# Performance work log

Hardware: AMD Instinct MI355X
Metric: run time of the kernel (lower is better)

Reference implementation:

```python
"""Hybrid diffusion / flow-matching backbone layer over latent tokens with a context prefix.

Each layer runs two token mixers as parallel head groups (Hymba-style) on the same
adaLN-modulated RMSNorm input:
  * differential attention (Diff-Transformer): 8 heads, two softmax maps per head,
    weights = softmax(q1 k1^T) - lambda * softmax(q2 k2^T), per-head RMSNorm, * (1 - lambda_init)
  * multi-head latent attention (DeepSeek-V3): 8 heads, low-rank q and kv compression,
    decoupled rotary key shared across heads
Both are fed by ONE combined input projection and merged by concatenation into ONE output
projection. The channel mixer is a gated MLP whose gate branch passes a centred depthwise
convolution (width 3) before SiLU. Latent positions use 2-D axial rotary embeddings
(row = t // GRID_W, col = t % GRID_W); context tokens carry no position. Context tokens
share all layer weights, are modulated by c_ctx, and read only context tokens; latent
queries attend in one softmax to all context keys plus all latent keys (bidirectional).

Inputs:  x (BATCH, SEQ, D_MODEL), c (BATCH, D_MODEL), ctx (BATCH, CTX_LEN, D_MODEL), c_ctx (D_MODEL,),
         per-layer parameters stacked on a leading DEPTH axis.
Output:  latent stream (BATCH, SEQ, D_MODEL) after the final RMSNorm.
"""
import math
import jax, jax.numpy as jnp
from jax import lax

D_MODEL = 2048
BATCH = 4
SEQ = 2048
DEPTH = 1

CTX_LEN = 256
GRID_W = 64

HEAD_DIM = 128
DA_HEADS = 8
DA_HALF = HEAD_DIM // 2
MLA_HEADS = 8
MLA_NOPE = 128
MLA_ROPE = 64
MLA_V = 128
Q_RANK = 384
KV_RANK = 256
ROPE_DIM = 64
ROPE_BASE = 10000.0
D_FF = 5632
CONV_W = 3
N_MOD = 6
EPS = 1e-6
Q_BLOCK = 128

DA_WIDTH = DA_HEADS * HEAD_DIM
MLA_WIDTH = MLA_HEADS * MLA_V
MIX_WIDTH = DA_WIDTH + MLA_WIDTH
MLA_QK = MLA_NOPE + MLA_ROPE
IN_WIDTH = 3 * DA_WIDTH + Q_RANK + KV_RANK + MLA_ROPE
DA_SCALE = 1.0 / math.sqrt(DA_HALF)
MLA_SCALE = 1.0 / math.sqrt(MLA_QK)


def _rmsnorm(x, w):
    xf = x.astype(jnp.float32)
    y = xf * lax.rsqrt(jnp.mean(xf * xf, axis=-1, keepdims=True) + EPS)
    return y.astype(x.dtype) * w


def _modulate(h, shift, scale):
    return h * (1.0 + scale) + shift


def _axial_rope_tables(n_tokens):
    rows = n_tokens // GRID_W
    row = jnp.broadcast_to(jnp.arange(rows)[:, None], (rows, GRID_W)).reshape(-1).astype(jnp.float32)
    col = jnp.broadcast_to(jnp.arange(GRID_W)[None, :], (rows, GRID_W)).reshape(-1).astype(jnp.float32)
    nf = ROPE_DIM // 4
    inv = ROPE_BASE ** (-jnp.arange(nf, dtype=jnp.float32) / nf)
    ang_r = row[:, None] * inv
    ang_c = col[:, None] * inv
    return (jnp.cos(ang_r), jnp.sin(ang_r), jnp.cos(ang_c), jnp.sin(ang_c))


def _rot(x, cos, sin):
    cos = cos.astype(x.dtype)
    sin = sin.astype(x.dtype)
    x1, x2 = jnp.split(x, 2, axis=-1)
    return jnp.concatenate([x1 * cos - x2 * sin, x2 * cos + x1 * sin], axis=-1)


def _axial_rope(x, tabs):
    cos_r, sin_r, cos_c, sin_c = tabs
    xr, xc = jnp.split(x, 2, axis=-1)
    return jnp.concatenate([_rot(xr, cos_r, sin_r), _rot(xc, cos_c, sin_c)], axis=-1)


def _mixer_inputs(h, tabs, w_in, q_norm_w, kv_norm_w, w_uq, w_ukv):
    """Combined input projection partitioned among the head groups; tabs=None for context."""
    B, T, _ = h.shape
    p = h @ w_in
    o1, o2, o3 = DA_WIDTH, 2 * DA_WIDTH, 3 * DA_WIDTH
    o4 = o3 + Q_RANK
    o5 = o4 + KV_RANK

    def heads(a, n):
        return a.reshape(B, T, n, -1).transpose(0, 2, 1, 3)

    q_da = heads(p[..., :o1], DA_HEADS)
    k_da = heads(p[..., o1:o2], DA_HEADS)
    v_da = heads(p[..., o2:o3], DA_HEADS)
    c_q = _rmsnorm(p[..., o3:o4], q_norm_w)
    c_kv = _rmsnorm(p[..., o4:o5], kv_norm_w)
    k_rope = p[..., o5:][:, None]
    q_mla = heads(c_q @ w_uq, MLA_HEADS)
    kv = heads(c_kv @ w_ukv, MLA_HEADS)
    q_nope, q_rope = q_mla[..., :MLA_NOPE], q_mla[..., MLA_NOPE:]
    k_nope, v_mla = kv[..., :MLA_NOPE], kv[..., MLA_NOPE:]
    if tabs is not None:
        q_da = jnp.concatenate([_axial_rope(q_da[..., :DA_HALF], tabs), _axial_rope(q_da[..., DA_HALF:], tabs)], -1)
        k_da = jnp.concatenate([_axial_rope(k_da[..., :DA_HALF], tabs), _axial_rope(k_da[..., DA_HALF:], tabs)], -1)
        q_rope = _axial_rope(q_rope, tabs)
        k_rope = _axial_rope(k_rope, tabs)
    q_mla = jnp.concatenate([q_nope, q_rope], axis=-1)
    k_mla = jnp.concatenate([k_nope, jnp.broadcast_to(k_rope, (B, MLA_HEADS, T, MLA_ROPE))], axis=-1)
    return q_da, k_da, v_da, q_mla, k_mla, v_mla


def _diff_attend(q, k, v, lam):
    q1, q2 = jnp.split(q, 2, axis=-1)
    k1, k2 = jnp.split(k, 2, axis=-1)
    s1 = jnp.einsum('bhqd,bhkd->bhqk', q1, k1).astype(jnp.float32) * DA_SCALE
    s2 = jnp.einsum('bhqd,bhkd->bhqk', q2, k2).astype(jnp.float32) * DA_SCALE
    w = jax.nn.softmax(s1, axis=-1) - lam * jax.nn.softmax(s2, axis=-1)
    return jnp.einsum('bhqk,bhkd->bhqd', w.astype(v.dtype), v)


def _softmax_attend(q, k, v, scale):
    s = jnp.einsum('bhqd,bhkd->bhqk', q, k).astype(jnp.float32) * scale
    p = jax.nn.softmax(s, axis=-1)
    return jnp.einsum('bhqk,bhkd->bhqd', p.astype(v.dtype), v)


def _sweep(block_fn, q):
    """Apply block_fn to consecutive 128-query blocks of q (B, H, S, d)."""
    B, H, S, d = q.shape
    nb = S // Q_BLOCK
    qb = q.reshape(B, H, nb, Q_BLOCK, d).transpose(2, 0, 1, 3, 4)
    out = lax.map(block_fn, qb)
    return out.transpose(1, 2, 0, 3, 4).reshape(B, H, S, out.shape[-1])


def _merge_heads(o_da, o_mla, subln_w, lambda_init):
    o_da = _rmsnorm(o_da, subln_w) * (1.0 - lambda_init)
    B, _, T, _ = o_da.shape
    o_da = o_da.transpose(0, 2, 1, 3).reshape(B, T, DA_WIDTH)
    o_mla = o_mla.transpose(0, 2, 1, 3).reshape(B, T, MLA_WIDTH)
    return jnp.concatenate([o_da, o_mla], axis=-1)


def _conv_ffn(h, w_up, conv_w, conv_b, w_down):
    g, u = jnp.split(h @ w_up, 2, axis=-1)
    T = g.shape[1]
    pad = CONV_W // 2
    gp = jnp.pad(g, ((0, 0), (pad, pad), (0, 0)))
    g = sum(gp[:, j:j + T] * conv_w[j] for j in range(CONV_W)) + conv_b
    return (jax.nn.silu(g) * u) @ w_down


def setup_inputs(seed: int = 0) -> dict:
    key = jax.random.key(seed)
    ks = jax.random.split(key, 24)
    f32 = jnp.float32

    def nrm(k, shape, fan_in, gain=1.0):
        return (gain * fan_in ** -0.5) * jax.random.normal(k, shape, f32)

    def gain(k, shape):
        return 1.0 + 0.05 * jax.random.normal(k, shape, f32)

    L = DEPTH
    return {
        "x": jax.random.normal(ks[0], (BATCH, SEQ, D_MODEL), f32),
        "c": jax.random.normal(ks[1], (BATCH, D_MODEL), f32),
        "ctx": jax.random.normal(ks[2], (BATCH, CTX_LEN, D_MODEL), f32),
        "c_ctx": jax.random.normal(ks[3], (D_MODEL,), f32),
        "w_ada": nrm(ks[4], (L, D_MODEL, N_MOD * D_MODEL), D_MODEL, 0.5),
        "b_ada": 0.02 * jax.random.normal(ks[5], (L, N_MOD * D_MODEL), f32),
        "norm1_w": gain(ks[6], (L, D_MODEL)),
        "w_in": nrm(ks[7], (L, D_MODEL, IN_WIDTH), D_MODEL),
        "q_norm_w": gain(ks[8], (L, Q_RANK)),
        "kv_norm_w": gain(ks[9], (L, KV_RANK)),
        "w_uq": nrm(ks[10], (L, Q_RANK, MLA_HEADS * MLA_QK), Q_RANK),
        "w_ukv": nrm(ks[11], (L, KV_RANK, MLA_HEADS * (MLA_NOPE + MLA_V)), KV_RANK),
        "lambda_q1": 0.1 * jax.random.normal(ks[12], (L, DA_HALF), f32),
        "lambda_k1": 0.1 * jax.random.normal(ks[13], (L, DA_HALF), f32),
        "lambda_q2": 0.1 * jax.random.normal(ks[14], (L, DA_HALF), f32),
        "lambda_k2": 0.1 * jax.random.normal(ks[15], (L, DA_HALF), f32),
        "subln_w": gain(ks[16], (L, HEAD_DIM)),
        "w_o": nrm(ks[17], (L, MIX_WIDTH, D_MODEL), MIX_WIDTH),
        "norm2_w": gain(ks[18], (L, D_MODEL)),
        "w_up": nrm(ks[19], (L, D_MODEL, 2 * D_FF), D_MODEL),
        "conv_w": nrm(ks[20], (L, CONV_W, D_FF), CONV_W),
        "conv_b": 0.02 * jax.random.normal(ks[21], (L, D_FF), f32),
        "w_down": nrm(ks[22], (L, D_FF, D_MODEL), D_FF),
        "final_w": gain(ks[23], (D_MODEL,)),
    }


def reference(x, c, ctx, c_ctx, w_ada, b_ada, norm1_w, w_in, q_norm_w, kv_norm_w, w_uq, w_ukv,
              lambda_q1, lambda_k1, lambda_q2, lambda_k2, subln_w, w_o, norm2_w, w_up,
              conv_w, conv_b, w_down, final_w):
    B, S, D = x.shape
    tabs = _axial_rope_tables(S)
    xc = jnp.broadcast_to(ctx, ctx.shape)
    sc_ = jax.nn.silu(c)
    scc = jax.nn.silu(c_ctx)
    for l in range(DEPTH):
        mod_x = (sc_ @ w_ada[l] + b_ada[l])[:, None, :]
        mod_c = (scc @ w_ada[l] + b_ada[l])[None, None, :]
        sh1, s1, g1, sh2, s2, g2 = jnp.split(mod_x, N_MOD, axis=-1)
        sh1c, s1c, g1c, sh2c, s2c, g2c = jnp.split(mod_c, N_MOD, axis=-1)
        lambda_init = 0.8 - 0.6 * math.exp(-0.3 * l)
        lam = (jnp.exp(jnp.sum(lambda_q1[l].astype(jnp.float32) * lambda_k1[l].astype(jnp.float32)))
               - jnp.exp(jnp.sum(lambda_q2[l].astype(jnp.float32) * lambda_k2[l].astype(jnp.float32)))
               + lambda_init)
        proj = (w_in[l], q_norm_w[l], kv_norm_w[l], w_uq[l], w_ukv[l])

        h = _modulate(_rmsnorm(x, norm1_w[l]), sh1, s1)
        hc = _modulate(_rmsnorm(xc, norm1_w[l]), sh1c, s1c)
        q_da, k_da, v_da, q_mla, k_mla, v_mla = _mixer_inputs(h, tabs, *proj)
        qc_da, kc_da, vc_da, qc_mla, kc_mla, vc_mla = _mixer_inputs(hc, None, *proj)
        k_da_all = jnp.concatenate([kc_da, k_da], axis=2)
        v_da_all = jnp.concatenate([vc_da, v_da], axis=2)
        k_mla_all = jnp.concatenate([kc_mla, k_mla], axis=2)
        v_mla_all = jnp.concatenate([vc_mla, v_mla], axis=2)
        o_da = _sweep(lambda qb: _diff_attend(qb, k_da_all, v_da_all, lam), q_da)
        o_mla = _sweep(lambda qb: _softmax_attend(qb, k_mla_all, v_mla_all, MLA_SCALE), q_mla)
        x = x + g1 * (_merge_heads(o_da, o_mla, subln_w[l], lambda_init) @ w_o[l])

        h2 = _modulate(_rmsnorm(x, norm2_w[l]), sh2, s2)
        x = x + g2 * _conv_ffn(h2, w_up[l], conv_w[l], conv_b[l], w_down[l])

        if l < DEPTH - 1:
            oc_da = _diff_attend(qc_da, kc_da, vc_da, lam)
            oc_mla = _softmax_attend(qc_mla, kc_mla, vc_mla, MLA_SCALE)
            xc = xc + g1c * (_merge_heads(oc_da, oc_mla, subln_w[l], lambda_init) @ w_o[l])
            hc2 = _modulate(_rmsnorm(xc, norm2_w[l]), sh2c, s2c)
            xc = xc + g2c * _conv_ffn(hc2, w_up[l], conv_w[l], conv_b[l], w_down[l])
    return _rmsnorm(x, final_w)
```

## Files before the change

### kernel.hip

```cpp
#include <hip/hip_runtime.h>
#include <hip/hip_cooperative_groups.h>
#include <cstdio>
#include <cstdint>
namespace cg = cooperative_groups;

#define LAS __attribute__((address_space(3)))
#define DI __device__ __forceinline__
typedef unsigned short bf16_t;
typedef short bf16x8 __attribute__((ext_vector_type(8)));
typedef short s16x4 __attribute__((ext_vector_type(4)));
typedef float f32x2 __attribute__((ext_vector_type(2)));
typedef float f32x4 __attribute__((ext_vector_type(4)));
typedef float f32x16 __attribute__((ext_vector_type(16)));
typedef unsigned u32x4 __attribute__((ext_vector_type(4)));
typedef unsigned u32x2 __attribute__((ext_vector_type(2)));
typedef __bf16 bf2_t __attribute__((ext_vector_type(2)));

constexpr int DM = 2048, NBATCH = 4, SEQ = 2048, CTXL = 256, NKEY = SEQ + CTXL;
constexpr int ML = NBATCH * SEQ, MC = NBATCH * CTXL, MT = ML + MC;
constexpr int INW = 3776, INWP = 3840, QRANK = 384, KVRANK = 256, DFF = 5632, NMODC = 6 * DM;
constexpr float EPS = 1e-6f;
constexpr size_t MiB = 1024 * 1024;
constexpr size_t WS_WIN = 0, WS_WUQ = 15 * MiB, WS_WUKV = 17 * MiB, WS_WO = 18 * MiB, WS_WUP = 26 * MiB, WS_WDN = 70 * MiB;
constexpr size_t WS_SMALL = 92 * MiB, WS_MOD = WS_SMALL, WS_ROPE = WS_SMALL + 256 * 1024, WS_SSQ = WS_SMALL + 512 * 1024;
constexpr size_t SSQ_BYTES = (size_t)(ML + MT) * 4;
constexpr size_t WS_BAR = WS_SSQ + 72 * 1024;
constexpr size_t WS_X1 = 93 * MiB, WS_H = 157 * MiB, WS_O1 = WS_H, WS_T = 193 * MiB;
constexpr size_t WS_QDA = WS_T, WS_KDA = WS_T + 16 * MiB, WS_VDA = WS_T + 34 * MiB, WS_CQ = WS_T + 52 * MiB, WS_CKV = WS_T + 58 * MiB,
                 WS_KR = WS_T + 63 * MiB, WS_QMLA = WS_T + 65 * MiB, WS_KVM = WS_T + 89 * MiB, WS_MRG = WS_T + 125 * MiB;
constexpr size_t WS_G = WS_T, WS_U = WS_T + 88 * MiB, WS_END = WS_T + 176 * MiB;
constexpr int LDS_MAIN = 131072, LDS_BYTES = LDS_MAIN + 64;
#ifndef PROBE_DUP
#define PROBE_DUP -1
#endif

DI unsigned pk2(float lo, float hi) { f32x2 v = {lo, hi}; bf2_t b = __builtin_convertvector(v, bf2_t); return __builtin_bit_cast(unsigned, b); }
DI float bflo(unsigned u) { return __builtin_bit_cast(float, u << 16); }
DI float bfhi(unsigned u) { return __builtin_bit_cast(float, u & 0xffff0000u); }
DI float wave_sum(float v) {
#pragma unroll
    for (int o = 1; o < 64; o <<= 1) v += __shfl_xor(v, o);
    return v;
}

namespace pg8 {
constexpr int BM = 256, BK = 64, HALF = 128, HTB = HALF * BK * 2, STAGE_BYTES = 8 * HTB, NXCD = 8, WGM = 8;
DI int lds_byte(int r, int c) { const int st = (r >> 4) * 2 + (c >> 5), rr = r & 15, cc = c & 31, ob = rr * 64 + cc * 2; return st * 1024 + (ob ^ (((ob >> 9) & 1) << 5)); }
DI void stage_rc(int b, int& R, int& C) { const int st = b / 1024, sb = b % 1024, swz = sb ^ (((sb >> 9) & 1) << 5); R = (st >> 1) * 16 + swz / 64; C = (st & 1) * 32 + (swz % 64) / 2; }
DI int perm32(int rho) { const int n = rho >> 4, i = rho & 15; return 8 * (i >> 2) + 4 * n + (i & 3); }
struct Unit { int pm, pn; };
struct Gemm { const bf16_t* A; const bf16_t* Bt; int M, N, K; };
struct StaticOrder {
    int nM, nN, nwg, G, c;
    DI void init(int M, int N, int G_, int c_) { nM = M / BM; nN = N / BM; nwg = nM * nN; G = G_; c = c_; }
    DI bool next(int i, Unit& u) const {
        const long L = (long)i * G + c; if (L >= nwg) return false;
        int wgid = (int)L; { const int q = nwg / NXCD, r = nwg % NXCD, xcd = wgid % NXCD, off = wgid / NXCD; wgid = (xcd < r ? xcd * (q + 1) : r * (q + 1) + (xcd - r) * q) + off; }
        const int nig = WGM * nN, gid = wgid / nig, fm = gid * WGM, gsz = (nM - fm) < WGM ? (nM - fm) : WGM;
        u.pm = fm + ((wgid % nig) % gsz); u.pn = (wgid % nig) / gsz; return true;
    }
};

template <class Epi, class Sched, bool ALIGN_EPI>
DI void gemm_phase(LAS unsigned char* lds, const Gemm g, const Sched& S, const Epi& E) {
    const int tid = threadIdx.x, wid = __builtin_amdgcn_readfirstlane(tid >> 6), lane = tid & 63, wr = wid >> 2, wc = wid & 3, fr = lane & 15, fq = lane >> 4;
    const int K = g.K, nt = K / BK;
    unsigned voffA[2], voffB[2];
#pragma unroll
    for (int i = 0; i < 2; ++i) { int R, C; stage_rc(tid * 16 + i * 8192, R, C); const int Rb = Epi::PERM ? ((R & ~31) + perm32(R & 31)) : R;
        voffA[i] = (unsigned)(R * K + C) * 2u; voffB[i] = (unsigned)(Rb * K + C) * 2u; }
    const size_t kstep = (size_t)(BK * 2);
    const size_t hstep = (size_t)HALF * K * 2;
    const size_t tstep = 2 * hstep;
    const unsigned ldsw = (unsigned)wid * 1024u;
    const int aoff = lds_byte(wr * 64 + fr, fq * 8), boff = lds_byte(wc * 32 + fr, fq * 8);
#define PG8_SA(b, h) (((b) * 2 + (h)) * HTB)
#define PG8_SB(b, h) ((4 + (b) * 2 + (h)) * HTB)
#define PG8_STAGE(bufoff, gbase, voff) do { _Pragma("unroll") for (int _i = 0; _i < 2; ++_i) \
        __builtin_amdgcn_global_load_lds((const unsigned*)((const char*)(gbase) + (voff)[_i]), (LAS unsigned*)(lds + (bufoff) + ldsw + _i * 8192), 16, 0, 0); } while (0)
#define PG8_LDA(dst, b, h) do { _Pragma("unroll") for (int m = 0; m < 4; ++m) _Pragma("unroll") for (int k = 0; k < 2; ++k) dst[m][k] = *(const LAS bf16x8*)(lds + PG8_SA(b, h) + aoff + m * 2048 + k * 1024); } while (0)
#define PG8_LDB(dst, b, h) do { _Pragma("unroll") for (int n = 0; n < 2; ++n) _Pragma("unroll") for (int k = 0; k < 2; ++k) dst[n][k] = *(const LAS bf16x8*)(lds + PG8_SB(b, h) + boff + n * 2048 + k * 1024); } while (0)
#define PG8_MMA(ai, bj, At, Bt) do { __builtin_amdgcn_s_setprio(1); _Pragma("unroll") for (int m = 0; m < 4; ++m) _Pragma("unroll") for (int n = 0; n < 2; ++n) _Pragma("unroll") for (int k = 0; k < 2; ++k) \
        acc[ai][bj][m][n] = __builtin_amdgcn_mfma_f32_16x16x32_bf16(Bt[n][k], At[m][k], acc[ai][bj][m][n], 0, 0, 0); __builtin_amdgcn_s_setprio(0); } while (0)
#define PG8_WAIT_V(n) asm volatile("s_waitcnt vmcnt(" #n ")" ::: "memory")
#define PG8_WAIT_L(n) asm volatile("s_waitcnt lgkmcnt(" #n ")" ::: "memory")
#define PG8_BAR __builtin_amdgcn_s_barrier()
#define PG8_SCHED __builtin_amdgcn_sched_barrier(0)
    Unit cur, nxt; int ui = 0;
    if (!S.next(0, cur)) return;
    f32x4 acc[2][2][4][2];
#pragma unroll
    for (int a = 0; a < 2; ++a)
#pragma unroll
        for (int b = 0; b < 2; ++b)
#pragma unroll
            for (int m = 0; m < 4; ++m)
#pragma unroll
                for (int n = 0; n < 2; ++n) acc[a][b][m][n] = (f32x4){0.f, 0.f, 0.f, 0.f};
    bf16x8 At[4][2], B0[2][2], B1[2][2];
    const char* cA = (const char*)g.A + (size_t)cur.pm * tstep; const char* cB = (const char*)g.Bt + (size_t)cur.pn * tstep;
    PG8_STAGE(PG8_SB(0, 0), cB, voffB); PG8_STAGE(PG8_SB(0, 1), cB + hstep, voffB); PG8_STAGE(PG8_SA(0, 0), cA, voffA); PG8_STAGE(PG8_SA(0, 1), cA + hstep, voffA);
    if (wr == 1) PG8_BAR;
    PG8_WAIT_V(2); PG8_BAR;
    PG8_STAGE(PG8_SB(1, 0), cB + kstep, voffB); PG8_STAGE(PG8_SA(1, 0), cA + kstep, voffA); PG8_STAGE(PG8_SB(1, 1), cB + hstep + kstep, voffB);
    PG8_WAIT_V(6); PG8_BAR;
    for (;;) {
        const bool has_next = S.next(ui + 1, nxt);
        const char* nA = has_next ? (const char*)g.A + (size_t)nxt.pm * tstep : cA; const char* nB = has_next ? (const char*)g.Bt + (size_t)nxt.pn * tstep : cB;
#pragma unroll 1
        for (int t = 0; t < nt; t += 2) {
            const bool last = (t == nt - 2);
            const char* a1 = cA + (size_t)(t + 1) * kstep;
            const char* a2 = last ? nA : cA + (size_t)(t + 2) * kstep; const char* b2 = last ? nB : cB + (size_t)(t + 2) * kstep;
            const char* a3 = a2 + kstep; const char* b3 = b2 + kstep;
            PG8_LDB(B0, 0, 0); PG8_LDB(B1, 0, 1); PG8_SCHED; PG8_LDA(At, 0, 0); PG8_STAGE(PG8_SA(1, 1), a1 + hstep, voffA);
            PG8_WAIT_V(8); PG8_WAIT_L(0); PG8_BAR; PG8_MMA(0, 0, At, B0); PG8_MMA(0, 1, At, B1); PG8_BAR; PG8_SCHED;
            PG8_LDA(At, 0, 1); PG8_STAGE(PG8_SB(0, 0), b2, voffB); PG8_STAGE(PG8_SB(0, 1), b2 + hstep, voffB); PG8_STAGE(PG8_SA(0, 0), a2, voffA);
            PG8_WAIT_V(8); PG8_WAIT_L(0); PG8_BAR; PG8_MMA(1, 0, At, B0); PG8_MMA(1, 1, At, B1); PG8_BAR; PG8_SCHED;
            PG8_LDB(B0, 1, 0); PG8_LDB(B1, 1, 1); PG8_SCHED; PG8_LDA(At, 1, 0); PG8_STAGE(PG8_SA(0, 1), a2 + hstep, voffA);
            PG8_WAIT_V(8); PG8_WAIT_L(0); PG8_BAR; PG8_MMA(0, 0, At, B0); PG8_MMA(0, 1, At, B1); PG8_BAR; PG8_SCHED;
            PG8_LDA(At, 1, 1); PG8_STAGE(PG8_SB(1, 0), b3, voffB); PG8_STAGE(PG8_SB(1, 1), b3 + hstep, voffB); PG8_STAGE(PG8_SA(1, 0), a3, voffA);
            PG8_WAIT_V(8); PG8_WAIT_L(0); PG8_BAR; PG8_MMA(1, 0, At, B0); PG8_MMA(1, 1, At, B1); PG8_BAR; PG8_SCHED;
        }
        if constexpr (ALIGN_EPI) { if (wr == 0) PG8_BAR; }
        E(acc, cur, wr, wc, fr, fq);
        if (!has_next) break;
#pragma unroll
        for (int a = 0; a < 2; ++a)
#pragma unroll
            for (int b = 0; b < 2; ++b)
#pragma unroll
                for (int m = 0; m < 4; ++m)
#pragma unroll
                    for (int n = 0; n < 2; ++n) acc[a][b][m][n] = (f32x4){0.f, 0.f, 0.f, 0.f};
        cur = nxt; cA = nA; cB = nB; ++ui;
        if constexpr (ALIGN_EPI) { if (wr == 1) PG8_BAR; }
    }
    PG8_WAIT_V(0);
    if constexpr (!ALIGN_EPI) { if (wr == 0) PG8_BAR; }
    PG8_BAR;
#undef PG8_SA
#undef PG8_SB
#undef PG8_STAGE
#undef PG8_LDA
#undef PG8_LDB
#undef PG8_MMA
#undef PG8_WAIT_V
#undef PG8_WAIT_L
// ... 68 lines not shown
                    const int row = u.pm * 256 + ai * 128 + wr * 64 + m * 16 + fr;
                    const float rstd = rsqrtf(ssq_q[row] * (1.0f / QRANK) + EPS);
                    f32x4 v0 = acc[ai][bj][m][0] * rstd, v1 = acc[ai][bj][m][1] * rstd;
                    if (gi >= 4) { const int t = row & 2047; const int pos = (gi == 5) ? (t & 63) : (t >> 6); rope4(v0, v1, rope + pos * 16 + 4 * fq); }
                    store_bf16_pair(qmla + (size_t)row * 1536 + cb, fq, v0, v1);
                    asm volatile("" ::: "memory");
                }
        }
    }
};
struct EpiKv {
    static constexpr bool PERM = false;
    bf16_t* kvm; const float* ssq_kv;
    DI void operator()(const f32x4 (&acc)[2][2][4][2], const Unit& u, int wr, int wc, int fr, int fq) const {
        const bool latent = u.pm < 32;
#pragma unroll
        for (int bj = 0; bj < 2; ++bj) {
            const int cb = u.pn * 256 + bj * 128 + wc * 32;
#pragma unroll
            for (int ai = 0; ai < 2; ++ai)
#pragma unroll
                for (int m = 0; m < 4; ++m) {
                    const int row = u.pm * 256 + ai * 128 + wr * 64 + m * 16 + fr;
                    const float rstd = rsqrtf(ssq_kv[row] * (1.0f / KVRANK) + EPS);
                    int b, t; if (latent) { b = row >> 11; t = row & 2047; } else { b = (row - ML) >> 8; t = (row - ML) & 255; }
                    const int keyrow = b * NKEY + (latent ? CTXL + t : t);
                    const f32x4 v0 = acc[ai][bj][m][0] * rstd, v1 = acc[ai][bj][m][1] * rstd;
                    store_bf16_pair(kvm + (size_t)keyrow * 2048 + cb, fq, v0, v1);
                    asm volatile("" ::: "memory");
                }
        }
    }
};
struct EpiRes {
    static constexpr bool PERM = false;
    const float* base; const float* gate; float* out;
    DI void operator()(const f32x4 (&acc)[2][2][4][2], const Unit& u, int wr, int wc, int fr, int fq) const {
        const int b = u.pm >> 3;
#pragma unroll
        for (int bj = 0; bj < 2; ++bj)
#pragma unroll
            for (int n = 0; n < 2; ++n) {
                const int col = u.pn * 256 + bj * 128 + wc * 32 + n * 16 + 4 * fq;
                const f32x4 gv = *(const f32x4*)(gate + (size_t)b * NMODC + col);
#pragma unroll
                for (int ai = 0; ai < 2; ++ai)
#pragma unroll
                    for (int m = 0; m < 4; ++m) {
                        const int row = u.pm * 256 + ai * 128 + wr * 64 + m * 16 + fr;
                        const size_t off = (size_t)row * DM + col;
                        const f32x4 bs = *(const f32x4*)(base + off);
                        *(f32x4*)(out + off) = bs + gv * acc[ai][bj][m][n];
                    }
            }
    }
};
struct EpiUp {
    static constexpr bool PERM = false;
    bf16_t *gbuf, *ubuf;
    DI void operator()(const f32x4 (&acc)[2][2][4][2], const Unit& u, int wr, int wc, int fr, int fq) const {
        const bool isg = u.pn < 22;
        bf16_t* basep = isg ? gbuf : ubuf;
        const int ct = (isg ? u.pn : u.pn - 22) * 256;
#pragma unroll
        for (int bj = 0; bj < 2; ++bj) {
            const int cb = ct + bj * 128 + wc * 32;
#pragma unroll
            for (int ai = 0; ai < 2; ++ai)
#pragma unroll
                for (int m = 0; m < 4; ++m) {
                    const int row = u.pm * 256 + ai * 128 + wr * 64 + m * 16 + fr;
                    store_bf16_pair(basep + (size_t)row * DFF + cb, fq, acc[ai][bj][m][0], acc[ai][bj][m][1]);
                }
        }
    }
};

DI s16x4 tr_read(LAS const unsigned char* p) { return __builtin_bit_cast(s16x4, __builtin_amdgcn_ds_read_tr16_b64_v4i16((LAS s16x4*)p)); }

template <int DQK>
DI void attn_pass(LAS unsigned char* lds, const bf16_t* qrow, const bf16_t* K0, int ldk0, const bf16_t* K1, int ldk1, const bf16_t* V, int ldv,
                  float cexp, f32x16 (&o)[4], float& lsum_out) {
    constexpr int KST = (DQK + 8) * 2, VST = 320, KBUF = 64 * KST, VBUF = 64 * VST, NKC = DQK / 8, KCH = (64 * NKC) / 512, NKK = DQK / 16, NT = NKEY / 64;
    const int tid = threadIdx.x, lane = tid & 63, r = lane & 31, h = lane >> 5;
    bf16x8 qf[NKK];
#pragma unroll
    for (int kk = 0; kk < NKK; ++kk) qf[kk] = *(const bf16x8*)(qrow + 16 * kk + 8 * h);
#pragma unroll
    for (int d = 0; d < 4; ++d)
#pragma unroll
        for (int i = 0; i < 16; ++i) o[d][i] = 0.f;
    float mrun = -INFINITY, lsum = 0.f;
    u32x4 kreg[KCH], vreg[2];
    constexpr int NC0 = (DQK == 64) ? 8 : 16, KCH0 = (64 * NC0) / 512;
    unsigned ksrc[KCH]; int kdst[KCH];
#pragma unroll
    for (int i = 0; i < KCH; ++i) {
        if (i < KCH0) { const int ci = tid + 512 * i, key = ci / NC0, c8 = ci % NC0; ksrc[i] = (unsigned)(key * ldk0 + 8 * c8); kdst[i] = key * KST + c8 * 16; }
        else { const int key = tid >> 3, c8 = tid & 7; ksrc[i] = (unsigned)(key * ldk1 + 8 * c8); kdst[i] = key * KST + (16 + c8) * 16; }
    }
    unsigned vsrc[2]; int vdst[2];
#pragma unroll
    for (int i = 0; i < 2; ++i) { const int ci = tid + 512 * i, key = ci >> 4, c8 = ci & 15; vsrc[i] = (unsigned)(key * ldv + 8 * c8); vdst[i] = 2 * KBUF + key * VST + c8 * 16; }
#define AT_GLOAD(t) do { const bf16_t* k0t = K0 + (size_t)(t) * 64 * ldk0; const bf16_t* k1t = K1 + (size_t)(t) * 64 * ldk1; const bf16_t* vt = V + (size_t)(t) * 64 * ldv; \
                         _Pragma("unroll") for (int i = 0; i < KCH; ++i) kreg[i] = *(const u32x4*)((i < KCH0 ? k0t : k1t) + ksrc[i]); \
                         _Pragma("unroll") for (int i = 0; i < 2; ++i) vreg[i] = *(const u32x4*)(vt + vsrc[i]); } while (0)
#define AT_LSTORE(b) do { _Pragma("unroll") for (int i = 0; i < KCH; ++i) *(LAS u32x4*)(lds + (b) * KBUF + kdst[i]) = kreg[i]; \
                          _Pragma("unroll") for (int i = 0; i < 2; ++i) *(LAS u32x4*)(lds + (b) * VBUF + vdst[i]) = vreg[i]; } while (0)
    const int koff = r * KST + 16 * h;
    const int i16 = lane & 15, q4 = i16 >> 2, p4 = i16 & 3, blk = (lane >> 4) & 1;
    const int voff = 2 * KBUF + (4 * h + q4) * VST + 32 * blk + 8 * p4;
    AT_GLOAD(0); AT_LSTORE(0); __syncthreads();
    for (int t = 0; t < NT; ++t) {
        const int b = t & 1;
        f32x16 st[2];
#pragma unroll
        for (int kb = 0; kb < 2; ++kb) {
#pragma unroll
            for (int i = 0; i < 16; ++i) st[kb][i] = 0.f;
#pragma unroll
            for (int kk = 0; kk < NKK; ++kk) {
                const bf16x8 kf = *(const LAS bf16x8*)(lds + b * KBUF + kb * 32 * KST + koff + 32 * kk);
                st[kb] = __builtin_amdgcn_mfma_f32_32x32x16_bf16(kf, qf[kk], st[kb], 0, 0, 0);
            }
        }
        float mx = st[0][0];
#pragma unroll
        for (int kb = 0; kb < 2; ++kb)
#pragma unroll
            for (int i = 0; i < 16; ++i) mx = fmaxf(mx, st[kb][i]);
        mx = fmaxf(mx, __shfl_xor(mx, 32));
        const float mn = fmaxf(mrun, mx);
        const float alpha = __builtin_amdgcn_exp2f((mrun - mn) * cexp);
        const float mc = mn * cexp;
        float ps = 0.f;
#pragma unroll
        for (int kb = 0; kb < 2; ++kb)
#pragma unroll
            for (int i = 0; i < 16; ++i) { const float pv = __builtin_amdgcn_exp2f(st[kb][i] * cexp - mc); st[kb][i] = pv; ps += pv; }
        lsum = lsum * alpha + ps; mrun = mn;
#pragma unroll
        for (int d = 0; d < 4; ++d)
#pragma unroll
            for (int i = 0; i < 16; ++i) o[d][i] *= alpha;
        if (t + 1 < NT) AT_GLOAD(t + 1);
#pragma unroll
        for (int ks = 0; ks < 4; ++ks) {
            const int kb = ks >> 1, s = ks & 1;
            u32x4 pw; pw.x = pk2(st[kb][8 * s + 0], st[kb][8 * s + 1]); pw.y = pk2(st[kb][8 * s + 2], st[kb][8 * s + 3]);
            pw.z = pk2(st[kb][8 * s + 4], st[kb][8 * s + 5]); pw.w = pk2(st[kb][8 * s + 6], st[kb][8 * s + 7]);
            const bf16x8 pf = __builtin_bit_cast(bf16x8, pw);
#pragma unroll
            for (int d = 0; d < 4; ++d) {
                LAS const unsigned char* ap = lds + b * VBUF + voff + (32 * kb + 16 * s) * VST + d * 64;
                const s16x4 lo = tr_read(ap), hi = tr_read(ap + 8 * VST);
                const bf16x8 vf = __builtin_shufflevector(lo, hi, 0, 1, 2, 3, 4, 5, 6, 7);
                o[d] = __builtin_amdgcn_mfma_f32_32x32x16_bf16(vf, pf, o[d], 0, 0, 0);
            }
        }
        if (t + 1 < NT) AT_LSTORE(b ^ 1);
        __syncthreads();
    }
#undef AT_GLOAD
#undef AT_LSTORE
    lsum += __shfl_xor(lsum, 32);
    lsum_out = lsum;
}

struct Ptrs {
    const float* in[24]; float* out; unsigned char* ws;
};

DI void attention_phase(LAS unsigned char* lds, const Ptrs& P) {
    const int tid = threadIdx.x, lane = tid & 63, wave = tid >> 6, r = lane & 31, h = lane >> 5;
    unsigned char* ws = P.ws;
    const bf16_t* QDA = (const bf16_t*)(ws + WS_QDA); const bf16_t* KDA = (const bf16_t*)(ws + WS_KDA); const bf16_t* VDA = (const bf16_t*)(ws + WS_VDA);
    const bf16_t* QMLA = (const bf16_t*)(ws + WS_QMLA); const bf16_t* KVM = (const bf16_t*)(ws + WS_KVM); const bf16_t* KR = (const bf16_t*)(ws + WS_KR);
    bf16_t* MRG = (bf16_t*)(ws + WS_MRG);
    float* O1 = (float*)(ws + WS_O1) + (size_t)blockIdx.x * (16 * 512 * 4);
    const float LOG2E = 1.4426950408889634f;
    float lam;
    { const float s1 = wave_sum(P.in[12][lane] * P.in[13][lane]), s2 = wave_sum(P.in[14][lane] * P.in[15][lane]); lam = expf(s1) - expf(s2) + 0.2f; }
    const float* subln = P.in[16];
    for (int it = blockIdx.x; it < 256; it += gridDim.x) {
        const int b = it >> 6, hd = (it >> 3) & 7, qb = it & 7;
        const int qr = b * SEQ + qb * 256 + wave * 32 + r;
        f32x16 o[4]; float l;
        const bf16_t* qrow = QDA + (size_t)qr * 1024 + hd * 128;
        const bf16_t* Kb = KDA + (size_t)b * NKEY * 1024 + hd * 128;
        const bf16_t* Vb = VDA + (size_t)b * NKEY * 1024 + hd * 128;
        const float c = 0.125f * LOG2E;
        attn_pass<64>(lds, qrow, Kb, 1024, Kb, 1024, Vb, 1024, c, o, l);
        { const float inv = 1.0f / l;
#pragma unroll
          for (int d = 0; d < 4; ++d)
#pragma unroll
              for (int g = 0; g < 4; ++g) { f32x4 v = {o[d][4 * g] * inv, o[d][4 * g + 1] * inv, o[d][4 * g + 2] * inv, o[d][4 * g + 3] * inv};
                  *(f32x4*)(O1 + ((size_t)(d * 4 + g) * 512 + tid) * 4) = v; } }
        attn_pass<64>(lds, qrow + 64, Kb + 64, 1024, Kb + 64, 1024, Vb, 1024, c, o, l);
        const float inv2 = lam / l;
        float ss = 0.f;
#pragma unroll
        for (int d = 0; d < 4; ++d) {
#pragma unroll
            for (int g = 0; g < 4; ++g) { const f32x4 v1 = *(const f32x4*)(O1 + ((size_t)(d * 4 + g) * 512 + tid) * 4);
#pragma unroll
                for (int j = 0; j < 4; ++j) { const float v = v1[j] - o[d][4 * g + j] * inv2; o[d][4 * g + j] = v; ss += v * v; } }
            asm volatile("" ::: "memory");
        }
        ss += __shfl_xor(ss, 32);
        const float rs = rsqrtf(ss * (1.0f / 128.0f) + EPS) * 0.8f;
        bf16_t* orow = MRG + (size_t)qr * 2048 + hd * 128;
#pragma unroll
        for (int d = 0; d < 4; ++d) {
#pragma unroll
            for (int g = 0; g < 4; ++g) { const int dv = 32 * d + 8 * g + 4 * h; const f32x4 w = *(const f32x4*)(subln + dv);
                u32x2 pw; pw.x = pk2(o[d][4 * g] * rs * w[0], o[d][4 * g + 1] * rs * w[1]); pw.y = pk2(o[d][4 * g + 2] * rs * w[2], o[d][4 * g + 3] * rs * w[3]);
                *(u32x2*)(orow + dv) = pw; }
            asm volatile("" ::: "memory");
        }
    }
}
DI void attention_mla_phase(LAS unsigned char* lds, const Ptrs& P) {
    const int tid = threadIdx.x, lane = tid & 63, wave = tid >> 6, r = lane & 31, h = lane >> 5;
    unsigned char* ws = P.ws;
    const bf16_t* QMLA = (const bf16_t*)(ws + WS_QMLA); const bf16_t* KVM = (const bf16_t*)(ws + WS_KVM); const bf16_t* KR = (const bf16_t*)(ws + WS_KR);
    bf16_t* MRG = (bf16_t*)(ws + WS_MRG);
    const float LOG2E = 1.4426950408889634f;
    (void)tid;
    for (int it = blockIdx.x; it < 256; it += gridDim.x) {
        const int b = it >> 6, hd = (it >> 3) & 7, qb = it & 7;
        const int qr = b * SEQ + qb * 256 + wave * 32 + r;
        f32x16 o[4]; float l;
        const bf16_t* qrow = QMLA + (size_t)qr * 1536 + hd * 192;
        const bf16_t* Kb = KVM + (size_t)b * NKEY * 2048 + hd * 256;
        const bf16_t* Krp = KR + (size_t)b * NKEY * 64;
        const float c = 0.07216878364870323f * LOG2E;
        attn_pass<192>(lds, qrow, Kb, 2048, Krp, 64, Kb + 128, 2048, c, o, l);
        const float inv = 1.0f / l;
        bf16_t* orow = MRG + (size_t)qr * 2048 + 1024 + hd * 128;
#pragma unroll
        for (int d = 0; d < 4; ++d)
#pragma unroll
            for (int g = 0; g < 4; ++g) { const int dv = 32 * d + 8 * g + 4 * h;
                u32x2 pw; pw.x = pk2(o[d][4 * g] * inv, o[d][4 * g + 1] * inv); pw.y = pk2(o[d][4 * g + 2] * inv, o[d][4 * g + 3] * inv);
                *(u32x2*)(orow + dv) = pw; }
    }
}

DI void ada_unit(LAS unsigned char* lds, const Ptrs& P, int u) {
    const int tid = threadIdx.x, lane = tid & 63, wave = tid >> 6;
    LAS float* sc = (LAS float*)lds; LAS float* red = (LAS float*)(lds + 40960);
    const float* c = P.in[1]; const float* cc = P.in[3]; const float* w_ada = P.in[4]; const float* b_ada = P.in[5];
    float* MOD = (float*)(P.ws + WS_MOD);
    for (int idx = tid; idx < 5 * DM; idx += 512) { const float v = idx < 4 * DM ? c[idx] : cc[idx - 4 * DM]; sc[idx] = v / (1.0f + __expf(-v)); }
    __syncthreads();
    const int cgp = tid & 15, rg = tid >> 4;
    float acc[5][4];
#pragma unroll
    for (int rr = 0; rr < 5; ++rr)
#pragma unroll
        for (int j = 0; j < 4; ++j) acc[rr][j] = 0.f;
    const float* wp = w_ada + (size_t)rg * NMODC + 64 * u + 4 * cgp;
#pragma unroll 8
    for (int i = 0; i < 64; ++i) {
        const f32x4 w = *(const f32x4*)(wp + (size_t)i * 32 * NMODC);
        const int k = rg + 32 * i;
#pragma unroll
        for (int rr = 0; rr < 5; ++rr) { const float s = sc[rr * DM + k];
#pragma unroll
            for (int j = 0; j < 4; ++j) acc[rr][j] += s * w[j]; }
    }
#pragma unroll
    for (int rr = 0; rr < 5; ++rr)
#pragma unroll
        for (int j = 0; j < 4; ++j) { float a = acc[rr][j]; a += __shfl_xor(a, 16); a += __shfl_xor(a, 32); if (lane < 16) red[(wave * 16 + lane) * 20 + rr * 4 + j] = a; }
    __syncthreads();
    if (tid < 320) { const int cg2 = tid / 20, rj = tid % 20, rr = rj >> 2, j = rj & 3; float s = 0.f;
#pragma unroll
        for (int w = 0; w < 8; ++w) s += red[(w * 16 + cg2) * 20 + rj];
        const int col = 64 * u + 4 * cg2 + j; MOD[(size_t)rr * NMODC + col] = s + b_ada[col]; }
    __syncthreads();
}

DI void transpose_unit(LAS unsigned char* lds, const float* W, int K, int N, bf16_t* Wt, int n0, int k0, const float* kscale) {
    const int tid = threadIdx.x;
    LAS float* sf = (LAS float*)lds;
    if (n0 >= N) {
#pragma unroll
        for (int i = 0; i < 2; ++i) { const int idx = tid + 512 * i, kc = idx & 15, n = idx >> 4; *(u32x4*)(Wt + (size_t)(n0 + n) * K + k0 + 8 * kc) = (u32x4){0u, 0u, 0u, 0u}; }
        return;
    }
#pragma unroll
    for (int i = 0; i < 4; ++i) { const int idx = tid + 512 * i, kr = idx >> 4, c4 = idx & 15;
        f32x4 v = *(const f32x4*)(W + (size_t)(k0 + kr) * N + n0 + 4 * c4);
        if (kscale) v = v * kscale[k0 + kr];
#pragma unroll
        for (int j = 0; j < 4; ++j) sf[kr * 65 + 4 * c4 + j] = v[j]; }
    __syncthreads();
#pragma unroll
    for (int i = 0; i < 2; ++i) { const int idx = tid + 512 * i, kc = idx & 15, n = idx >> 4;
        float f[8];
#pragma unroll
        for (int j = 0; j < 8; ++j) f[j] = sf[(8 * kc + j) * 65 + n];
        u32x4 w; w.x = pk2(f[0], f[1]); w.y = pk2(f[2], f[3]); w.z = pk2(f[4], f[5]); w.w = pk2(f[6], f[7]);
        *(u32x4*)(Wt + (size_t)(n0 + n) * K + k0 + 8 * kc) = w; }
    __syncthreads();
}

DI void p0_phase(LAS unsigned char* lds, const Ptrs& P) {
    unsigned char* ws = P.ws;
    constexpr int U_ADA = 192, U_ROPE = 1;
    constexpr int T0 = 60 * 16, T1 = 24 * 3, T2 = 32 * 2;
    constexpr int NU = U_ADA + U_ROPE + T0 + T1 + T2;
    for (int u = blockIdx.x; u < NU; u += gridDim.x) {
        if (u < U_ADA) { ada_unit(lds, P, u); continue; }
        if (u == U_ADA) {
            f32x2* rope = (f32x2*)(ws + WS_ROPE);
            for (int idx = threadIdx.x; idx < 1024; idx += 512) { const int pos = idx >> 4, i = idx & 15;
                const double inv = pow(10000.0, -(double)i / 16.0); const double ang = (double)pos * (double)(float)inv;
                rope[idx] = (f32x2){(float)cos(ang), (float)sin(ang)}; }
            continue;
        }
        int v = u - U_ADA - U_ROPE;
        if (v < T0) { transpose_unit(lds, P.in[7], DM, INW, (bf16_t*)(ws + WS_WIN), (v % 60) * 64, (v / 60) * 128, nullptr); continue; } v -= T0;
        if (v < T1) { transpose_unit(lds, P.in[10], QRANK, 1536, (bf16_t*)(ws + WS_WUQ), (v % 24) * 64, (v / 24) * 128, P.in[8]); continue; } v -= T1;
        transpose_unit(lds, P.in[11], KVRANK, 2048, (bf16_t*)(ws + WS_WUKV), (v % 32) * 64, (v / 32) * 128, P.in[9]);
    }
}
DI void convert_wo_wup(LAS unsigned char* lds, const Ptrs& P, int idx, int nblk) {
    unsigned char* ws = P.ws;
    constexpr int T3 = 32 * 16, T4 = 176 * 16;
    for (int v = idx; v < T3 + T4; v += nblk) {
        if (v < T3) transpose_unit(lds, P.in[17], DM, DM, (bf16_t*)(ws + WS_WO), (v % 32) * 64, (v / 32) * 128, nullptr);
        else { const int w = v - T3; transpose_unit(lds, P.in[19], DM, 2 * DFF, (bf16_t*)(ws + WS_WUP), (w % 176) * 64, (w / 176) * 128, nullptr); }
    }
}
DI void convert_wdown(LAS unsigned char* lds, const Ptrs& P, int idx, int nblk) {
    constexpr int T5 = 32 * 44;
    for (int v = idx; v < T5; v += nblk) transpose_unit(lds, P.in[22], DFF, DM, (bf16_t*)(P.ws + WS_WDN), (v % 32) * 64, (v / 32) * 128, nullptr);
}

DI void norm_mod_phase(const float* X, const float* XC, int nrows, const float* nw, const float* MOD, int shift_idx, int scale_idx, bf16_t* H) {
    const int lane = threadIdx.x & 63, wave = threadIdx.x >> 6;
    for (int row = blockIdx.x * 8 + wave; row < nrows; row += gridDim.x * 8) {
        const float* xr = row < ML ? X + (size_t)row * DM : XC + (size_t)(row - ML) * DM;
        const int mb = row < ML ? (row >> 11) : 4;
        const float* sh = MOD + (size_t)mb * NMODC + shift_idx * DM; const float* scl = MOD + (size_t)mb * NMODC + scale_idx * DM;
        f32x4 v[8]; float ss = 0.f;
#pragma unroll
        for (int i = 0; i < 8; ++i) { v[i] = *(const f32x4*)(xr + 4 * (lane + 64 * i)); ss += (v[i][0] * v[i][0] + v[i][1] * v[i][1]) + (v[i][2] * v[i][2] + v[i][3] * v[i][3]); }
        ss = wave_sum(ss);
        const float rstd = rsqrtf(ss * (1.0f / DM) + EPS);
#pragma unroll
        for (int i = 0; i < 8; ++i) { const int col = 4 * (lane + 64 * i);
            const f32x4 w = *(const f32x4*)(nw + col), s = *(const f32x4*)(scl + col), t = *(const f32x4*)(sh + col);
            const f32x4 y = (v[i] * rstd) * w * (s + 1.0f) + t;
            u32x2 pw; pw.x = pk2(y[0], y[1]); pw.y = pk2(y[2], y[3]);
            *(u32x2*)(H + (size_t)row * DM + col) = pw; }
    }
}
DI void final_norm_phase(const float* xin, float* out, const float* fw) {
    const int lane = threadIdx.x & 63, wave = threadIdx.x >> 6;
    for (int row = blockIdx.x * 8 + wave; row < ML; row += gridDim.x * 8) {
        const float* xr = xin + (size_t)row * DM; float* orow = out + (size_t)row * DM;
        f32x4 v[8]; float ss = 0.f;
#pragma unroll
        for (int i = 0; i < 8; ++i) { v[i] = *(const f32x4*)(xr + 4 * (lane + 64 * i)); ss += (v[i][0] * v[i][0] + v[i][1] * v[i][1]) + (v[i][2] * v[i][2] + v[i][3] * v[i][3]); }
        ss = wave_sum(ss);
        const float rstd = rsqrtf(ss * (1.0f / DM) + EPS);
#pragma unroll
        for (int i = 0; i < 8; ++i) { const int col = 4 * (lane + 64 * i); const f32x4 w = *(const f32x4*)(fw + col); *(f32x4*)(orow + col) = (v[i] * rstd) * w; }
    }
}
DI void unpack8(const u32x4& w, float (&f)[8]) { f[0] = bflo(w.x); f[1] = bfhi(w.x); f[2] = bflo(w.y); f[3] = bfhi(w.y); f[4] = bflo(w.z); f[5] = bfhi(w.z); f[6] = bflo(w.w); f[7] = bfhi(w.w); }
DI void act_phase(const bf16_t* G, const bf16_t* U, bf16_t* OUT, int nrows, const float* conv_w, const float* conv_b) {
    constexpr int NCC = DFF / 8, RCH = 16; const int TOTAL = (nrows / RCH) * NCC;
    for (int item = blockIdx.x * 512 + threadIdx.x; item < TOTAL; item += gridDim.x * 512) {
        const int cc = item % NCC, rc = item / NCC, t0 = rc * RCH, f = cc * 8;
        float w0[8], w1[8], w2[8], bb[8];
#pragma unroll
        for (int j = 0; j < 8; j += 4) { const f32x4 a = *(const f32x4*)(conv_w + f + j), b = *(const f32x4*)(conv_w + DFF + f + j), c = *(const f32x4*)(conv_w + 2 * DFF + f + j), d = *(const f32x4*)(conv_b + f + j);
#pragma unroll
            for (int q = 0; q < 4; ++q) { w0[j + q] = a[q]; w1[j + q] = b[q]; w2[j + q] = c[q]; bb[j + q] = d[q]; } }
        float prev[8], cur[8], nxt[8], uu[8];
        const bf16_t* gp = G + (size_t)t0 * DFF + f; const bf16_t* up = U + (size_t)t0 * DFF + f; bf16_t* op = OUT + (size_t)t0 * DFF + f;
        if (t0 & 2047) unpack8(*(const u32x4*)(gp - DFF), prev); else {
#pragma unroll
            for (int j = 0; j < 8; ++j) prev[j] = 0.f; }
        unpack8(*(const u32x4*)gp, cur);
#pragma unroll 4
        for (int i = 0; i < RCH; ++i) {
            const int t = t0 + i;
            if ((t & 2047) != 2047) unpack8(*(const u32x4*)(gp + (size_t)(i + 1) * DFF), nxt); else {
#pragma unroll
                for (int j = 0; j < 8; ++j) nxt[j] = 0.f; }
            unpack8(*(const u32x4*)(up + (size_t)i * DFF), uu);
            float a[8];
#pragma unroll
            for (int j = 0; j < 8; ++j) { const float z = w0[j] * prev[j] + w1[j] * cur[j] + w2[j] * nxt[j] + bb[j]; a[j] = z / (1.0f + __expf(-z)) * uu[j]; prev[j] = cur[j]; cur[j] = nxt[j]; }
            u32x4 w; w.x = pk2(a[0], a[1]); w.y = pk2(a[2], a[3]); w.z = pk2(a[4], a[5]); w.w = pk2(a[6], a[7]);
            *(u32x4*)(op + (size_t)i * DFF) = w;
        }
    }
}


#define XB_TMO      128
#define XB_XCNT(j)  (256  + 64 * (j))
#define XB_XSUB(j)  (1280 + 64 * (j))
#define XB_XGEN(j)  (2304 + 64 * (j))
#define XB_TOP      3328
#define XB_TOPGEN   3392
#define XCD_BAR_WORDS 3456
#define XB_SPIN_CAP (1u << 22)
DI unsigned xb_ld(unsigned* p)              { return __hip_atomic_load(p, __ATOMIC_RELAXED, __HIP_MEMORY_SCOPE_AGENT); }
DI unsigned xb_add(unsigned* p, unsigned v) { return __hip_atomic_fetch_add(p, v, __ATOMIC_RELAXED, __HIP_MEMORY_SCOPE_AGENT); }
DI unsigned xb_xcc_id() { return (unsigned)__builtin_amdgcn_s_getreg((3 << 11) | 20) & 0xFu; }
#define XB_SPIN(cond, bar) do { unsigned _sp = 0; while (cond) { __builtin_amdgcn_s_sleep(1); \
    if ((++_sp & 255u) == 0u) { if (xb_ld(&(bar)[XB_TMO])) break; if (_sp > XB_SPIN_CAP) { atomicAdd(&(bar)[XB_TMO], 1u); break; } } } } while (0)
struct XcdBarrier { unsigned* bar; unsigned x; volatile LAS unsigned* st; };
DI XcdBarrier xcd_barrier_post(unsigned* bar, volatile LAS unsigned* st) {
    XcdBarrier b; b.bar = bar; b.x = xb_xcc_id(); b.st = st;
    if (threadIdx.x == 0) (void)xb_add(&bar[XB_XCNT(b.x)], 1u);
    return b;
}
DI void xcd_barrier_complete(unsigned* bar, unsigned x, unsigned& nloc, unsigned& nx) {
    const unsigned G = gridDim.x * gridDim.y * gridDim.z;
    unsigned sum, cnt, mine, sp = 0u;
    for (;;) {
        sum = 0u; cnt = 0u; mine = 0u;
#pragma unroll
        for (unsigned j = 0; j < 16; ++j) { const unsigned c = xb_ld(&bar[XB_XCNT(j)]); sum += c; cnt += (c > 0u) ? 1u : 0u; mine = (j == x) ? c : mine; }
        if (sum == G) break;
        __builtin_amdgcn_s_sleep(1);
        if ((++sp & 255u) == 0u) { if (xb_ld(&bar[XB_TMO])) break; if (sp > XB_SPIN_CAP) { atomicAdd(&bar[XB_TMO], 1u); break; } }
    }
    nloc = mine > 0u ? mine : 1u; nx = cnt > 0u ? cnt : 1u;
}
DI void xcd_barrier(const XcdBarrier& b) {
    asm volatile("s_waitcnt vmcnt(0)" ::: "memory");
    __syncthreads();
    if (threadIdx.x == 0) {
        unsigned* bar = b.bar;
        __builtin_amdgcn_s_waitcnt(0);
        unsigned nloc = b.st[0], nx = b.st[1];
        if (nloc == 0u) { xcd_barrier_complete(bar, b.x, nloc, nx); b.st[0] = nloc; b.st[1] = nx; }
        const unsigned old = xb_add(&bar[XB_XSUB(b.x)], 1u);
        const unsigned gen = old / nloc;
        if (old + 1u == (gen + 1u) * nloc) {
            __builtin_amdgcn_fence(__ATOMIC_RELEASE, "agent");
            asm volatile("s_waitcnt vmcnt(0)" ::: "memory");
            const unsigned og = xb_add(&bar[XB_TOP], 1u);
            const unsigned tg = og / nx;
            if (og + 1u == (tg + 1u) * nx) xb_add(&bar[XB_TOPGEN], 1u);
            else XB_SPIN(xb_ld(&bar[XB_TOPGEN]) == tg, bar);
            __builtin_amdgcn_fence(__ATOMIC_ACQUIRE, "agent");
            xb_add(&bar[XB_XGEN(b.x)], 1u);
            asm volatile("s_waitcnt vmcnt(0)" ::: "memory");
        } else {
            XB_SPIN(xb_ld(&bar[XB_XGEN(b.x)]) == gen, bar);
// ... 139 lines not shown
```

Before: 1.291 ms.

## Software-pipeline attention PV matmul one tile behind and use lazy softmax rescaling

```diff
diff --git a/kernel.hip b/kernel.hip
--- a/kernel.hip
+++ b/kernel.hip
@@ -37,6 +37,7 @@
 DI unsigned pk2(float lo, float hi) { f32x2 v = {lo, hi}; bf2_t b = __builtin_convertvector(v, bf2_t); return __builtin_bit_cast(unsigned, b); }
 DI float bflo(unsigned u) { return __builtin_bit_cast(float, u << 16); }
 DI float bfhi(unsigned u) { return __builtin_bit_cast(float, u & 0xffff0000u); }
+DI int tid_fresh() { int t = threadIdx.x; asm volatile("" : "+v"(t)); return t; }
 DI float wave_sum(float v) {
 #pragma unroll
     for (int o = 1; o < 64; o <<= 1) v += __shfl_xor(v, o);
@@ -63,7 +64,7 @@
 
 template <class Epi, class Sched, bool ALIGN_EPI>
 DI void gemm_phase(LAS unsigned char* lds, const Gemm g, const Sched& S, const Epi& E) {
-    const int tid = threadIdx.x, wid = __builtin_amdgcn_readfirstlane(tid >> 6), lane = tid & 63, wr = wid >> 2, wc = wid & 3, fr = lane & 15, fq = lane >> 4;
+    const int tid = tid_fresh(), wid = __builtin_amdgcn_readfirstlane(tid >> 6), lane = tid & 63, wr = wid >> 2, wc = wid & 3, fr = lane & 15, fq = lane >> 4;
     const int K = g.K, nt = K / BK;
     unsigned voffA[2], voffB[2];
 #pragma unroll
@@ -298,7 +299,7 @@
 DI void attn_pass(LAS unsigned char* lds, const bf16_t* qrow, const bf16_t* K0, int ldk0, const bf16_t* K1, int ldk1, const bf16_t* V, int ldv,
                   float cexp, f32x16 (&o)[4], float& lsum_out) {
     constexpr int KST = (DQK + 8) * 2, VST = 320, KBUF = 64 * KST, VBUF = 64 * VST, NKC = DQK / 8, KCH = (64 * NKC) / 512, NKK = DQK / 16, NT = NKEY / 64;
-    const int tid = threadIdx.x, lane = tid & 63, r = lane & 31, h = lane >> 5;
+    const int tid = tid_fresh(), lane = tid & 63, r = lane & 31, h = lane >> 5;
     bf16x8 qf[NKK];
 #pragma unroll
     for (int kk = 0; kk < NKK; ++kk) qf[kk] = *(const bf16x8*)(qrow + 16 * kk + 8 * h);
@@ -321,12 +322,21 @@
 #define AT_GLOAD(t) do { const bf16_t* k0t = K0 + (size_t)(t) * 64 * ldk0; const bf16_t* k1t = K1 + (size_t)(t) * 64 * ldk1; const bf16_t* vt = V + (size_t)(t) * 64 * ldv; \
                          _Pragma("unroll") for (int i = 0; i < KCH; ++i) kreg[i] = *(const u32x4*)((i < KCH0 ? k0t : k1t) + ksrc[i]); \
                          _Pragma("unroll") for (int i = 0; i < 2; ++i) vreg[i] = *(const u32x4*)(vt + vsrc[i]); } while (0)
-#define AT_LSTORE(b) do { _Pragma("unroll") for (int i = 0; i < KCH; ++i) *(LAS u32x4*)(lds + (b) * KBUF + kdst[i]) = kreg[i]; \
-                          _Pragma("unroll") for (int i = 0; i < 2; ++i) *(LAS u32x4*)(lds + (b) * VBUF + vdst[i]) = vreg[i]; } while (0)
+#define AT_LSTORE(kb_, vb_) do { _Pragma("unroll") for (int i = 0; i < KCH; ++i) *(LAS u32x4*)(lds + (kb_) * KBUF + kdst[i]) = kreg[i]; \
+                          _Pragma("unroll") for (int i = 0; i < 2; ++i) *(LAS u32x4*)(lds + (vb_) * VBUF + vdst[i]) = vreg[i]; } while (0)
+#define AT_PV(vb_) do { _Pragma("unroll") for (int ks = 0; ks < 4; ++ks) { const bf16x8 pf = __builtin_bit_cast(bf16x8, pprev[ks]); \
+            _Pragma("unroll") for (int d = 0; d < 4; ++d) { LAS const unsigned char* ap = lds + (vb_) * VBUF + voff + (16 * ks) * VST + d * 64; \
+                const s16x4 lo = tr_read(ap), hi = tr_read(ap + 8 * VST); const bf16x8 vf = __builtin_shufflevector(lo, hi, 0, 1, 2, 3, 4, 5, 6, 7); \
+                o[d] = __builtin_amdgcn_mfma_f32_32x32x16_bf16(vf, pf, o[d], 0, 0, 0); } } } while (0)
     const int koff = r * KST + 16 * h;
     const int i16 = lane & 15, q4 = i16 >> 2, p4 = i16 & 3, blk = (lane >> 4) & 1;
     const int voff = 2 * KBUF + (4 * h + q4) * VST + 32 * blk + 8 * p4;
-    AT_GLOAD(0); AT_LSTORE(0); __syncthreads();
+    u32x4 pprev[4];
+#pragma unroll
+    for (int ks = 0; ks < 4; ++ks) pprev[ks] = (u32x4){0u, 0u, 0u, 0u};
+    AT_GLOAD(0); AT_LSTORE(0, 0); __syncthreads();
+    int vb_prev = 2, vb_cur = 0, vb_next = 1;
+#pragma unroll 1
     for (int t = 0; t < NT; ++t) {
         const int b = t & 1;
         f32x16 st[2];
@@ -340,45 +350,44 @@
                 st[kb] = __builtin_amdgcn_mfma_f32_32x32x16_bf16(kf, qf[kk], st[kb], 0, 0, 0);
             }
         }
+        if (t + 1 < NT) AT_GLOAD(t + 1);
+        if (t > 0) AT_PV(vb_prev);
         float mx = st[0][0];
 #pragma unroll
         for (int kb = 0; kb < 2; ++kb)
 #pragma unroll
             for (int i = 0; i < 16; ++i) mx = fmaxf(mx, st[kb][i]);
-        mx = fmaxf(mx, __shfl_xor(mx, 32));
-        const float mn = fmaxf(mrun, mx);
-        const float alpha = __builtin_amdgcn_exp2f((mrun - mn) * cexp);
-        const float mc = mn * cexp;
+        mx = fmaxf(mx, __shfl_xor(mx, 32)) * cexp;
+        if (__builtin_amdgcn_ballot_w64(mx > mrun + 8.0f) != 0ull) {
+            const float mn = fmaxf(mrun, mx);
+            const float alpha = __builtin_amdgcn_exp2f(mrun - mn);
+            lsum *= alpha; mrun = mn;
+#pragma unroll
+            for (int d = 0; d < 4; ++d)
+#pragma unroll
+                for (int i = 0; i < 16; ++i) o[d][i] *= alpha;
+        }
         float ps = 0.f;
 #pragma unroll
         for (int kb = 0; kb < 2; ++kb)
 #pragma unroll
-            for (int i = 0; i < 16; ++i) { const float pv = __builtin_amdgcn_exp2f(st[kb][i] * cexp - mc); st[kb][i] = pv; ps += pv; }
-        lsum = lsum * alpha + ps; mrun = mn;
-#pragma unroll
-        for (int d = 0; d < 4; ++d)
-#pragma unroll
-            for (int i = 0; i < 16; ++i) o[d][i] *= alpha;
-        if (t + 1 < NT) AT_GLOAD(t + 1);
+            for (int i = 0; i < 16; ++i) { const float pv = __builtin_amdgcn_exp2f(st[kb][i] * cexp - mrun); st[kb][i] = pv; ps += pv; }
+        lsum += ps;
 #pragma unroll
         for (int ks = 0; ks < 4; ++ks) {
             const int kb = ks >> 1, s = ks & 1;
-            u32x4 pw; pw.x = pk2(st[kb][8 * s + 0], st[kb][8 * s + 1]); pw.y = pk2(st[kb][8 * s + 2], st[kb][8 * s + 3]);
-            pw.z = pk2(st[kb][8 * s + 4], st[kb][8 * s + 5]); pw.w = pk2(st[kb][8 * s + 6], st[kb][8 * s + 7]);
-            const bf16x8 pf = __builtin_bit_cast(bf16x8, pw);
-#pragma unroll
-            for (int d = 0; d < 4; ++d) {
-                LAS const unsigned char* ap = lds + b * VBUF + voff + (32 * kb + 16 * s) * VST + d * 64;
-                const s16x4 lo = tr_read(ap), hi = tr_read(ap + 8 * VST);
-                const bf16x8 vf = __builtin_shufflevector(lo, hi, 0, 1, 2, 3, 4, 5, 6, 7);
-                o[d] = __builtin_amdgcn_mfma_f32_32x32x16_bf16(vf, pf, o[d], 0, 0, 0);
-            }
-        }
-        if (t + 1 < NT) AT_LSTORE(b ^ 1);
+            pprev[ks].x = pk2(st[kb][8 * s + 0], st[kb][8 * s + 1]); pprev[ks].y = pk2(st[kb][8 * s + 2], st[kb][8 * s + 3]);
+            pprev[ks].z = pk2(st[kb][8 * s + 4], st[kb][8 * s + 5]); pprev[ks].w = pk2(st[kb][8 * s + 6], st[kb][8 * s + 7]);
+        }
+        if (t + 1 < NT) AT_LSTORE(b ^ 1, vb_next);
         __syncthreads();
-    }
+        { const int tmp = vb_prev; vb_prev = vb_cur; vb_cur = vb_next; vb_next = tmp; }
+    }
+    AT_PV(vb_prev);
+    __syncthreads();
 #undef AT_GLOAD
 #undef AT_LSTORE
+#undef AT_PV
     lsum += __shfl_xor(lsum, 32);
     lsum_out = lsum;
 }
@@ -500,7 +509,7 @@
 }
 
 DI void transpose_unit(LAS unsigned char* lds, const float* W, int K, int N, bf16_t* Wt, int n0, int k0, const float* kscale) {
-    const int tid = threadIdx.x;
+    const int tid = tid_fresh();
     LAS float* sf = (LAS float*)lds;
     if (n0 >= N) {
 #pragma unroll
@@ -558,7 +567,7 @@
 }
 
 DI void norm_mod_phase(const float* X, const float* XC, int nrows, const float* nw, const float* MOD, int shift_idx, int scale_idx, bf16_t* H) {
-    const int lane = threadIdx.x & 63, wave = threadIdx.x >> 6;
+    const int tf = tid_fresh(), lane = tf & 63, wave = tf >> 6;
     for (int row = blockIdx.x * 8 + wave; row < nrows; row += gridDim.x * 8) {
         const float* xr = row < ML ? X + (size_t)row * DM : XC + (size_t)(row - ML) * DM;
         const int mb = row < ML ? (row >> 11) : 4;
@@ -577,7 +586,7 @@
     }
 }
 DI void final_norm_phase(const float* xin, float* out, const float* fw) {
-    const int lane = threadIdx.x & 63, wave = threadIdx.x >> 6;
+    const int tf = tid_fresh(), lane = tf & 63, wave = tf >> 6;
     for (int row = blockIdx.x * 8 + wave; row < ML; row += gridDim.x * 8) {
         const float* xr = xin + (size_t)row * DM; float* orow = out + (size_t)row * DM;
         f32x4 v[8]; float ss = 0.f;
@@ -592,7 +601,7 @@
 DI void unpack8(const u32x4& w, float (&f)[8]) { f[0] = bflo(w.x); f[1] = bfhi(w.x); f[2] = bflo(w.y); f[3] = bfhi(w.y); f[4] = bflo(w.z); f[5] = bfhi(w.z); f[6] = bflo(w.w); f[7] = bfhi(w.w); }
 DI void act_phase(const bf16_t* G, const bf16_t* U, bf16_t* OUT, int nrows, const float* conv_w, const float* conv_b) {
     constexpr int NCC = DFF / 8, RCH = 16; const int TOTAL = (nrows / RCH) * NCC;
-    for (int item = blockIdx.x * 512 + threadIdx.x; item < TOTAL; item += gridDim.x * 512) {
+    for (int item = blockIdx.x * 512 + tid_fresh(); item < TOTAL; item += gridDim.x * 512) {
         const int cc = item % NCC, rc = item / NCC, t0 = rc * RCH, f = cc * 8;
         float w0[8], w1[8], w2[8], bb[8];
 #pragma unroll
```

After: 1.264 ms. 1.02x faster.
